# Performance work log

Measured on AMD Instinct MI355X. Metric: run time of the kernel, lower is better.

Reference implementation:

```python
"""Hybrid streaming-encoder trunk: DEPTH layers, each a single pre-RMSNorm mixer sub-layer
with two parallel head groups that read the same normalised input:
  group A: Conformer convolution module (GLU -> causal depthwise conv w=31 -> LayerNorm -> swish)
  group B: Griffin/Hawk RG-LRU (causal depthwise conv w=4 -> real-gated linear recurrence)
Both branches are widened Mamba-style with a SiLU gate path. A single combined input
projection produces every branch stream; the gated branch outputs are concatenated over
head groups and mapped back by a single output projection (which also plays the role of
the Conformer's final pointwise projection for group A's rows). Final RMSNorm at the end.

Inputs:  x (BATCH, SEQ, D_MODEL) float32 plus per-layer parameters stacked on a leading DEPTH axis.
Output:  (BATCH, SEQ, D_MODEL)
"""
import jax, jax.numpy as jnp
from jax import lax

D_MODEL = 2048
BATCH = 1
SEQ = 8192
DEPTH = 4


D_MIX = D_MODEL
D_CONV = D_MIX // 2
D_LRU = D_MIX - D_CONV
CONV_WIDTH = 31
LRU_CONV_WIDTH = 4
LRU_HEADS = 8
LRU_HEAD_DIM = D_LRU // LRU_HEADS
LRU_C = 8.0
D_IN = 2 * D_CONV + D_CONV + D_LRU + D_LRU
RMS_EPS = 1e-6
LN_EPS = 1e-5


def rms_norm(x, g):
    xf = x.astype(jnp.float32)
    y = xf * lax.rsqrt(jnp.mean(xf * xf, axis=-1, keepdims=True) + RMS_EPS)
    return (y * g.astype(jnp.float32)).astype(x.dtype)


def layer_norm(x, g, b):
    xf = x.astype(jnp.float32)
    mu = jnp.mean(xf, axis=-1, keepdims=True)
    xc = xf - mu
    var = jnp.mean(xc * xc, axis=-1, keepdims=True)
    y = xc * lax.rsqrt(var + LN_EPS)
    return (y * g.astype(jnp.float32) + b.astype(jnp.float32)).astype(x.dtype)


def causal_depthwise_conv(x, w, b):
    k = w.shape[0]
    out = lax.conv_general_dilated(
        x, w[:, None, :].astype(x.dtype), window_strides=(1,), padding=[(k - 1, 0)],
        dimension_numbers=("NWC", "WIO", "NWC"), feature_group_count=x.shape[-1])
    return out + b.astype(x.dtype)


def block_diag_linear(x, w, b):
    bsz, s, _ = x.shape
    xh = x.reshape(bsz, s, LRU_HEADS, LRU_HEAD_DIM)
    y = jnp.einsum("bshi,hij->bshj", xh, w.astype(x.dtype))
    return y.reshape(bsz, s, D_LRU) + b.astype(x.dtype)


def conformer_conv_branch(v, gate, dw_w, dw_b, ln_g, ln_b):
    c = v * jax.nn.sigmoid(gate)
    c = causal_depthwise_conv(c, dw_w, dw_b)
    c = layer_norm(c, ln_g, ln_b)
    return jax.nn.silu(c)


def rglru_branch(xl, conv_w, conv_b, wa, ba, wx, bx, lam):
    xc = causal_depthwise_conv(xl, conv_w, conv_b)
    xf = xc.astype(jnp.float32)
    r = jax.nn.sigmoid(block_diag_linear(xc, wa, ba).astype(jnp.float32))
    i = jax.nn.sigmoid(block_diag_linear(xc, wx, bx).astype(jnp.float32))
    log_a = LRU_C * r * jax.nn.log_sigmoid(lam.astype(jnp.float32))
    a = jnp.exp(log_a)
    mult = jnp.sqrt(-jnp.expm1(2.0 * log_a))
    bterm = mult * (i * xf)

    def combine(left, right):
        a1, b1 = left
        a2, b2 = right
        return a1 * a2, a2 * b1 + b2

    _, h = lax.associative_scan(combine, (a, bterm), axis=1)
    return h.astype(xl.dtype)


def setup_inputs(seed: int = 0) -> dict:
    key = jax.random.key(seed)
    ks = jax.random.split(key, 20)
    f32 = jnp.float32
    x = jax.random.normal(ks[0], (BATCH, SEQ, D_MODEL), f32)
    norm_g = 1.0 + 0.02 * jax.random.normal(ks[1], (DEPTH, D_MODEL), f32)
    w_in = jax.random.normal(ks[2], (DEPTH, D_MODEL, D_IN), f32) * D_MODEL ** -0.5
    conv_dw_w = jax.random.normal(ks[3], (DEPTH, CONV_WIDTH, D_CONV), f32) * CONV_WIDTH ** -0.5
    conv_dw_b = 0.02 * jax.random.normal(ks[4], (DEPTH, D_CONV), f32)
    conv_ln_g = 1.0 + 0.02 * jax.random.normal(ks[5], (DEPTH, D_CONV), f32)
    conv_ln_b = 0.02 * jax.random.normal(ks[6], (DEPTH, D_CONV), f32)
    lru_conv_w = jax.random.normal(ks[7], (DEPTH, LRU_CONV_WIDTH, D_LRU), f32) * LRU_CONV_WIDTH ** -0.5
    lru_conv_b = 0.02 * jax.random.normal(ks[8], (DEPTH, D_LRU), f32)
    lru_wa = jax.random.normal(ks[9], (DEPTH, LRU_HEADS, LRU_HEAD_DIM, LRU_HEAD_DIM), f32) * LRU_HEAD_DIM ** -0.5
    lru_ba = 0.02 * jax.random.normal(ks[10], (DEPTH, D_LRU), f32)
    lru_wx = jax.random.normal(ks[11], (DEPTH, LRU_HEADS, LRU_HEAD_DIM, LRU_HEAD_DIM), f32) * LRU_HEAD_DIM ** -0.5
    lru_bx = 0.02 * jax.random.normal(ks[12], (DEPTH, D_LRU), f32)
    a_c = jax.random.uniform(ks[13], (DEPTH, D_LRU), f32, 0.9, 0.999)
    p = a_c ** (1.0 / LRU_C)
    lru_lambda = jnp.log(p) - jnp.log1p(-p)
    w_out = jax.random.normal(ks[14], (DEPTH, D_MIX, D_MODEL), f32) * D_MIX ** -0.5
    final_g = 1.0 + 0.02 * jax.random.normal(ks[15], (D_MODEL,), f32)
    return {"x": x, "norm_g": norm_g, "w_in": w_in,
            "conv_dw_w": conv_dw_w, "conv_dw_b": conv_dw_b, "conv_ln_g": conv_ln_g, "conv_ln_b": conv_ln_b,
            "lru_conv_w": lru_conv_w, "lru_conv_b": lru_conv_b, "lru_wa": lru_wa, "lru_ba": lru_ba,
            "lru_wx": lru_wx, "lru_bx": lru_bx, "lru_lambda": lru_lambda,
            "w_out": w_out, "final_g": final_g}


def reference(x, norm_g, w_in, conv_dw_w, conv_dw_b, conv_ln_g, conv_ln_b,
              lru_conv_w, lru_conv_b, lru_wa, lru_ba, lru_wx, lru_bx, lru_lambda,
              w_out, final_g):
    splits = [D_CONV, 2 * D_CONV, 3 * D_CONV, 3 * D_CONV + D_LRU]
    for l in range(DEPTH):
        h = rms_norm(x, norm_g[l])
        u = jnp.einsum("bsd,de->bse", h, w_in[l].astype(h.dtype))
        glu_v, glu_g, z_conv, x_lru, z_lru = jnp.split(u, splits, axis=-1)
        y_conv = conformer_conv_branch(glu_v, glu_g, conv_dw_w[l], conv_dw_b[l],
                                       conv_ln_g[l], conv_ln_b[l]) * jax.nn.silu(z_conv)
        y_lru = rglru_branch(x_lru, lru_conv_w[l], lru_conv_b[l], lru_wa[l], lru_ba[l],
                             lru_wx[l], lru_bx[l], lru_lambda[l]) * jax.nn.silu(z_lru)
        y = jnp.concatenate([y_conv, y_lru], axis=-1)
        x = x + jnp.einsum("bse,ed->bsd", y, w_out[l].astype(y.dtype))
    return rms_norm(x, final_g)
```

## Files before the change

### kernel.hip

```cpp
#include <hip/hip_runtime.h>
#include <cstdio>
#include <cstdint>

#ifndef MK_ONE_LAUNCH
#define MK_ONE_LAUNCH 1
#endif

#define LAS __attribute__((address_space(3)))
#define GAS __attribute__((address_space(1)))
typedef unsigned short bf16_t;
typedef short bf16x8 __attribute__((ext_vector_type(8)));
typedef float f32x4 __attribute__((ext_vector_type(4)));
typedef float f32x2 __attribute__((ext_vector_type(2)));
typedef unsigned u32x4 __attribute__((ext_vector_type(4)));
typedef unsigned u32x2 __attribute__((ext_vector_type(2)));

constexpr int S = 8192, D = 2048, DEPTH = 4, DC = 1024, DL = 1024, DIN = 5120, NHEAD = 8, HD = 128, CW = 31, LW = 4;
constexpr int UW = 4096;
constexpr float RMS_EPS = 1e-6f, LN_EPS = 1e-5f;
constexpr int NTHREADS = 512, NWAVES = 8;
constexpr int LDS_BYTES = 147456;
constexpr int LCH = 256, NLCH = S / LCH;
constexpr int XROW = 272;
constexpr int CW_BAR = 4096, CW_LRU = 16384;

constexpr size_t MiB = 1u << 20;
constexpr size_t WS_CTL = 0, CTL_ZERO_BYTES = 1 * MiB;
constexpr size_t WS_WINT = 2 * MiB;
constexpr size_t WS_WOUTT = 82 * MiB;
constexpr size_t WS_XB = 114 * MiB;
constexpr size_t WS_U = 146 * MiB;
constexpr size_t WS_Y = 210 * MiB;
constexpr size_t WS_SSQ = 242 * MiB;
constexpr size_t WS_SUM = 243 * MiB;
constexpr size_t WS_WG = 244 * MiB;
constexpr size_t WS_END = 246 * MiB;

__device__ __forceinline__ int opaque_tid(int wave);
#define MAKE_RSRC(p, bytes) __builtin_amdgcn_make_buffer_rsrc((void*)(p), 0, (int)(bytes), 0x00020000)
__device__ __forceinline__ unsigned f2bf(float f) { unsigned u = __builtin_bit_cast(unsigned, f); return (u + 0x7fffu + ((u >> 16) & 1u)) >> 16; }
__device__ __forceinline__ unsigned pk2(float lo, float hi) { return f2bf(lo) | (f2bf(hi) << 16); }
__device__ __forceinline__ float bflo(unsigned w) { return __builtin_bit_cast(float, w << 16); }
__device__ __forceinline__ float bfhi(unsigned w) { return __builtin_bit_cast(float, w & 0xffff0000u); }
__device__ __forceinline__ float u2f(unsigned u) { return __builtin_bit_cast(float, u); }
__device__ __forceinline__ float bf2f(bf16_t b) { return __builtin_bit_cast(float, (unsigned)b << 16); }
__device__ __forceinline__ float sigm(float x) { return 1.f / (1.f + __expf(-x)); }
__device__ __forceinline__ float siluf(float x) { return x * sigm(x); }
__device__ __forceinline__ float wave_sum(float v) {
#pragma unroll
    for (int o = 1; o < 64; o <<= 1) v += __shfl_xor(v, o);
    return v;
}
__device__ __forceinline__ float neg_expm1(float x) {
    float p = 1.f + x * (1.f / 8.f); p = 1.f + x * (1.f / 7.f) * p; p = 1.f + x * (1.f / 6.f) * p; p = 1.f + x * (1.f / 5.f) * p; p = 1.f + x * 0.25f * p; p = 1.f + x * (1.f / 3.f) * p; p = 1.f + x * 0.5f * p;
    const float big = 1.f - __builtin_amdgcn_exp2f(x * 1.44269504089f);
    return x > -0.35f ? -x * p : big;
}
__device__ __forceinline__ float log_sigmoid(float x) { return fminf(x, 0.f) - log1pf(expf(-fabsf(x))); }
__host__ __device__ __forceinline__ int src_col(int np) { if (np < 2048) { const int p = np >> 8, j = np & 255; return j < 128 ? 128 * p + j : 1024 + 128 * p + (j - 128); } return np; }

#define XB_TMO      128
#define XB_XCNT(j)  (256  + 64 * (j))
#define XB_XSUB(j)  (1280 + 64 * (j))
#define XB_XGEN(j)  (2304 + 64 * (j))
#define XB_TOP      3328
#define XB_TOPGEN   3392
#define XCD_BAR_WORDS 3456
#define XB_SPIN_CAP (1u << 18)
__device__ __forceinline__ unsigned xb_ld(unsigned* p)              { return __hip_atomic_load(p, __ATOMIC_RELAXED, __HIP_MEMORY_SCOPE_AGENT); }
__device__ __forceinline__ unsigned xb_add(unsigned* p, unsigned v) { return __hip_atomic_fetch_add(p, v, __ATOMIC_RELAXED, __HIP_MEMORY_SCOPE_AGENT); }
__device__ __forceinline__ unsigned xb_xcc_id() { return (unsigned)__builtin_amdgcn_s_getreg((3 << 11) | 20) & 0xFu; }
#define XB_SPIN(cond, bar) do { unsigned _sp = 0; while (cond) { __builtin_amdgcn_s_sleep(1); \
    if ((++_sp & 255u) == 0u) { if (xb_ld(&(bar)[XB_TMO])) break; if (_sp > XB_SPIN_CAP) { atomicAdd(&(bar)[XB_TMO], 1u); break; } } } } while (0)
struct XcdBarrier { unsigned* bar; unsigned x; volatile LAS unsigned* st; int wave; };
__device__ __forceinline__ XcdBarrier xcd_barrier_post(unsigned* bar, volatile LAS unsigned* st) {
    XcdBarrier b; b.bar = bar; b.x = xb_xcc_id(); b.st = st;
    if (threadIdx.x == 0) (void)xb_add(&bar[XB_XCNT(b.x)], 1u);
    return b;
}
__device__ __forceinline__ void xcd_barrier_complete(unsigned* bar, unsigned x, unsigned& nloc, unsigned& nx) {
    const unsigned G = gridDim.x * gridDim.y * gridDim.z;
    unsigned sum, cnt, mine, sp = 0u;
    for (;;) {
        sum = 0u; cnt = 0u; mine = 0u;
#pragma unroll
        for (unsigned j = 0; j < 16; ++j) { const unsigned c = xb_ld(&bar[XB_XCNT(j)]); sum += c; cnt += (c > 0u) ? 1u : 0u; mine = (j == x) ? c : mine; }
        if (sum == G) break;
        __builtin_amdgcn_s_sleep(1);
        if ((++sp & 255u) == 0u) { if (xb_ld(&bar[XB_TMO])) break; if (sp > XB_SPIN_CAP) { atomicAdd(&bar[XB_TMO], 1u); break; } }
    }
// ... 218 lines not shown
            PG8_WAIT_L(8); PG8_BAR; PG8_WAIT_L(0); PG8_MMA(0, 0, At, B0); PG8_BAR; PG8_SCHED;
            PG8_LDB(B1, 1, 1); PG8_STAGE(PG8_SB(1, 0), b3, voffB);
            PG8_BAR; PG8_WAIT_L(0); PG8_MMA(0, 1, At, B1); PG8_BAR;
            PG8_LDA(At, 1, 1); PG8_STAGE(PG8_SA(1, 0), a3, voffA);
            PG8_BAR; PG8_WAIT_L(0); PG8_MMA(1, 0, At, B0); PG8_BAR; PG8_SCHED;
            PG8_STAGE(PG8_SB(1, 1), b3 + hstep, voffB);
            PG8_WAIT_V(6); PG8_BAR; PG8_MMA(1, 1, At, B1); PG8_BAR;
            }
        }
        if constexpr (ALIGN_EPI) { if (wr == 0) PG8_BAR; }
        if constexpr (!Epi::AFTER_DRAIN) { E(acc, cur, wr, wc, fr, fq, ui); S.done(cur); }
        if (!has_next) break;
#pragma unroll
        for (int a = 0; a < 2; ++a)
#pragma unroll
            for (int b = 0; b < 2; ++b)
#pragma unroll
                for (int m = 0; m < 4; ++m)
#pragma unroll
                    for (int n = 0; n < 2; ++n) acc[a][b][m][n] = (f32x4){0.f, 0.f, 0.f, 0.f};
        cur = nxt; cA = nA; cB = nB; ++ui;
        if constexpr (ALIGN_EPI) { if (wr == 1) PG8_BAR; }
    }
    PG8_WAIT_V(0);
    if constexpr (!ALIGN_EPI) { if (wr == 0) PG8_BAR; }
    PG8_BAR;
    if constexpr (Epi::AFTER_DRAIN) { E.fused(acc, cur, wr, wc, fr, fq, lds, wid, lane); S.done(cur); }
#undef PG8_SA
#undef PG8_SB
#undef PG8_STAGE
#undef PG8_LDA
#undef PG8_LDB
#undef PG8_MMA
#undef PG8_WAIT_V
#undef PG8_WAIT_L
#undef PG8_BAR
#undef PG8_SCHED
}
}

__device__ __forceinline__ int opaque_tid(int wave) { int ln = __builtin_amdgcn_mbcnt_hi(~0u, __builtin_amdgcn_mbcnt_lo(~0u, 0u)); asm volatile("" : "+v"(ln)); return wave * 64 + ln; }
#define PHASE_TID(F) do { const int _t = opaque_tid((F).wave); (F).tid = _t; (F).lane = _t & 63; } while (0)
__device__ __forceinline__ void transpose_item(const float* W, int K, int N, bf16_t* WT, int dst_row0, int src_col0, const float* gk, LAS float* scr, int k0, int lane) {
    f32x4 v[16]; const int r0 = lane >> 4, c4 = (lane & 15) * 4;
    const float* wp = W + (size_t)(k0 + r0) * N + src_col0 + c4;
#pragma unroll
    for (int i = 0; i < 16; ++i) v[i] = *(const f32x4*)(wp + (size_t)(4 * i) * N);
    if (gk) {
#pragma unroll
        for (int i = 0; i < 16; ++i) v[i] = v[i] * gk[k0 + r0 + 4 * i]; }
#pragma unroll
    for (int i = 0; i < 16; ++i) { LAS float* d = scr + (r0 + 4 * i) * 65 + c4; d[0] = v[i][0]; d[1] = v[i][1]; d[2] = v[i][2]; d[3] = v[i][3]; }
    asm volatile("s_waitcnt lgkmcnt(0)" ::: "memory");
    const int c = lane & 7;
#pragma unroll
    for (int j = 0; j < 8; ++j) { const int n = (lane >> 3) + 8 * j; const LAS float* sp = scr + (8 * c) * 65 + n;
        u32x4 o; o.x = pk2(sp[0 * 65], sp[1 * 65]); o.y = pk2(sp[2 * 65], sp[3 * 65]); o.z = pk2(sp[4 * 65], sp[5 * 65]); o.w = pk2(sp[6 * 65], sp[7 * 65]);
        *(u32x4*)(WT + (size_t)(dst_row0 + n) * K + k0 + 8 * c) = o; }
    asm volatile("s_waitcnt lgkmcnt(0)" ::: "memory");
}
__device__ __forceinline__ void p_prologue(Frame& F) {
    PHASE_TID(F);
    LAS float* scr = (LAS float*)(F.lds + F.wave * 17408);
    const int gw = F.bid * NWAVES + F.wave, NGW = F.G * NWAVES;
    constexpr int I_IN = (D / 64) * (DIN / 64), I_OUT = (D / 64) * (D / 64), I_G = NHEAD * 2 * (HD / 64) * (HD / 64), I_L = I_IN + I_OUT + I_G;
    for (int it = gw; it < DEPTH * I_L; it += NGW) {
        const int l = it / I_L; int r = it % I_L;
        if (r >= I_IN + I_OUT) { r -= I_IN + I_OUT; const int hg = r >> 2, kb = (r >> 1) & 1, nb = r & 1, h = hg >> 1, gsel = hg & 1;
            transpose_item((gsel ? F.wx : F.wa) + (size_t)(l * NHEAD + h) * HD * HD, HD, HD, F.WgT + (size_t)((l * NHEAD + h) * 2 + gsel) * HD * HD, 64 * nb, 64 * nb, nullptr, scr, 64 * kb, F.lane);
        } else if (r < I_IN) { const int kb = r / (DIN / 64), nb = r % (DIN / 64);
            transpose_item(F.w_in + (size_t)l * D * DIN, D, DIN, F.WinT + (size_t)l * DIN * D, 64 * nb, src_col(64 * nb), F.norm_g + l * D, scr, 64 * kb, F.lane);
        } else { r -= I_IN; const int kb = r / (D / 64), nb = r % (D / 64);
            transpose_item(F.w_out + (size_t)l * D * D, D, D, F.WoutT + (size_t)l * D * D, 64 * nb, 64 * nb, nullptr, scr, 64 * kb, F.lane); }
    }
    for (int m = gw; m < S; m += NGW) {
        const f32x4* xr = (const f32x4*)(F.x + (size_t)m * D) + F.lane; u32x2* ob = (u32x2*)(F.XB + (size_t)m * D) + F.lane; float s = 0.f;
#pragma unroll
        for (int j = 0; j < 8; ++j) { const f32x4 v = xr[64 * j]; s += (v.x * v.x + v.y * v.y) + (v.z * v.z + v.w * v.w); u32x2 w; w.x = pk2(v.x, v.y); w.y = pk2(v.z, v.w); ob[64 * j] = w; }
        s = wave_sum(s);
        if (F.lane < 32) F.SSQ[F.lane * S + m] = F.lane == 0 ? s : 0.f;
    }
}

template <int NV> __device__ __forceinline__ void block_sum(float (&v)[NV], LAS float* red  , int wave, int lane) {
#pragma unroll
    for (int i = 0; i < NV; ++i) { const float s = wave_sum(v[i]); if (lane == 0) red[i * 8 + wave] = s; }
    __syncthreads();
#pragma unroll
    for (int i = 0; i < NV; ++i) { const LAS f32x4* p = (const LAS f32x4*)(red + i * 8); const f32x4 a = p[0], b = p[1]; v[i] = ((a.x + a.y) + (a.z + a.w)) + ((b.x + b.y) + (b.z + b.w)); }
    __syncthreads();
}
constexpr int CT = 16;
__device__ __forceinline__ void conv_item(Frame& F, int l, int item) {
    LAS unsigned char* cs = F.lds;
    LAS float* red = (LAS float*)(F.lds + 62 * 2048);
    const int t0 = item * 32, c0 = 2 * F.tid;
    {
        const auto rus = MAKE_RSRC(F.U, (size_t)S * UW * 2); const int c16 = F.tid & 127, rb = F.tid >> 7; u32x4 v[16];
#pragma unroll
        for (int i = 0; i < 16; ++i) { const int row = rb + 4 * i, sidx = t0 - 30 + row; v[i] = (u32x4){0u, 0u, 0u, 0u};
            if (row < 62 && sidx >= 0) v[i] = __builtin_bit_cast(u32x4, __builtin_amdgcn_raw_buffer_load_b128(rus, c16 * 16, sidx * (UW * 2), 0)); }
#pragma unroll
        for (int i = 0; i < 16; ++i) { const int row = rb + 4 * i; if (row < 62) *(LAS u32x4*)(cs + row * 2048 + c16 * 16) = v[i]; }
    }
    __syncthreads();
    float w0[31], w1[31];
    const auto rw = MAKE_RSRC(F.cdw_w + (size_t)l * CW * DC, CW * DC * 4);
#pragma unroll
    for (int j = 0; j < 31; ++j) { const f32x2 t = __builtin_bit_cast(f32x2, __builtin_amdgcn_raw_buffer_load_b64(rw, c0 * 4, (30 - j) * DC * 4, 0)); w0[j] = t.x; w1[j] = t.y; }
    const f32x2 bias = *(const f32x2*)(F.cdw_b + l * DC + c0);
    const f32x2 lg = *(const f32x2*)(F.cln_g + l * DC + c0), lb = *(const f32x2*)(F.cln_b + l * DC + c0);
    const auto ru = MAKE_RSRC(F.U, (size_t)S * UW * 2); const auto ry = MAKE_RSRC(F.Y, (size_t)S * D * 2);
#pragma unroll 1
    for (int hb = 0; hb < 32 / CT; ++hb) {
        float a0[CT], a1[CT];
#pragma unroll
        for (int i = 0; i < CT; ++i) { a0[i] = bias.x; a1[i] = bias.y; }
        const LAS unsigned char* cp = cs + (hb * CT) * 2048 + F.tid * 4;
#pragma unroll
        for (int si = 0; si < CT + 30; ++si) {
            const unsigned cw = *(const LAS unsigned*)(cp + si * 2048);
            const float x0 = bflo(cw), x1 = bfhi(cw);
#pragma unroll
            for (int i = 0; i < CT; ++i) { const int j = i + 30 - si; if (j >= 0 && j <= 30) { a0[i] += w0[j] * x0; a1[i] += w1[j] * x1; } }
        }
        float sv[CT];
#pragma unroll
        for (int i = 0; i < CT; ++i) sv[i] = a0[i] + a1[i];
        block_sum<CT>(sv, red, F.wave, F.lane);
#pragma unroll
        for (int i = 0; i < CT; ++i) { const float mean = sv[i] * (1.f / DC); a0[i] -= mean; a1[i] -= mean; sv[i] = a0[i] * a0[i] + a1[i] * a1[i]; }
        block_sum<CT>(sv, red, F.wave, F.lane);
#pragma unroll
        for (int i = 0; i < CT; ++i) {
            const int t = t0 + hb * CT + i;
            const float rstd = 1.f / sqrtf(sv[i] * (1.f / DC) + LN_EPS);
            const unsigned zw = __builtin_amdgcn_raw_buffer_load_b32(ru, (1024 + c0) * 2, t * (UW * 2), 0);
            const float y0 = siluf(a0[i] * rstd * lg.x + lb.x) * bflo(zw), y1 = siluf(a1[i] * rstd * lg.y + lb.y) * bfhi(zw);
            __builtin_amdgcn_raw_buffer_store_b32(pk2(y0, y1), ry, c0 * 2, t * (D * 2), 0);
        }
    }
    __syncthreads();
}
#define DPP_ROW_SHR(x, oldv, d) __builtin_bit_cast(float, __builtin_amdgcn_update_dpp(__builtin_bit_cast(int, (float)(oldv)), __builtin_bit_cast(int, (float)(x)), 0x110 + (d), 0xf, 0xf, false))
#define DPP_ROW_BCAST15(x) __builtin_bit_cast(float, __builtin_amdgcn_update_dpp(0, __builtin_bit_cast(int, (float)(x)), 0x15F, 0xf, 0xf, false))
__device__ __forceinline__ unsigned* lru_flag(Frame& F, int l, int c, int h) { return F.ctl + CW_LRU + 64 * ((l * NLCH + c) * NHEAD + h); }
__device__ __forceinline__ void lru_item(Frame& F, int l, int item) {
    const int c = item >> 3, h = item & 7, t0 = c * LCH, ch0 = h * HD;
    LAS unsigned char* xhi = F.lds; LAS unsigned char* xlo = F.lds + LCH * XROW;
    const int tid = F.tid, lane = F.lane, w = F.wave, fr = lane & 15, fq = lane >> 4;
    const auto ru = MAKE_RSRC(F.U, (size_t)S * UW * 2); const auto ry = MAKE_RSRC(F.Y, (size_t)S * D * 2);
    const int chl = ch0 + 16 * w + 4 * fq;
    const f32x4 vba = *(const f32x4*)(F.ba + l * DL + chl), vbx = *(const f32x4*)(F.bx + l * DL + chl), vlam = *(const f32x4*)(F.lam + l * DL + chl);
    float c8[4];
#pragma unroll
    for (int j = 0; j < 4; ++j) c8[j] = 8.f * log_sigmoid(vlam[j]);
    {
        const int tg = tid >> 4, cg = tid & 15, tb = 8 * tg;
        const float* cw = F.lcw + (size_t)l * LW * DL + ch0 + 8 * cg;
        f32x4 wk[4][2];
#pragma unroll
        for (int k = 0; k < 4; ++k) { wk[k][0] = *(const f32x4*)(cw + (size_t)k * DL); wk[k][1] = *(const f32x4*)(cw + (size_t)k * DL + 4); }
        const f32x4 bb0 = *(const f32x4*)(F.lcb + l * DL + ch0 + 8 * cg), bb1 = *(const f32x4*)(F.lcb + l * DL + ch0 + 8 * cg + 4);
        u32x4 rows[11];
#pragma unroll
        for (int r = 0; r < 11; ++r) { const int sidx = t0 + tb - 3 + r; rows[r] = (u32x4){0u, 0u, 0u, 0u};
            if (sidx >= 0) rows[r] = __builtin_bit_cast(u32x4, __builtin_amdgcn_raw_buffer_load_b128(ru, (2048 + ch0 + 8 * cg) * 2, sidx * (UW * 2), 0)); }
#pragma unroll
        for (int i = 0; i < 8; ++i) {
            f32x4 a0 = bb0, a1 = bb1;
#pragma unroll
            for (int k = 0; k < 4; ++k) { const u32x4 q = rows[i + k];
                a0[0] += wk[k][0][0] * bflo(q.x); a0[1] += wk[k][0][1] * bfhi(q.x); a0[2] += wk[k][0][2] * bflo(q.y); a0[3] += wk[k][0][3] * bfhi(q.y);
                a1[0] += wk[k][1][0] * bflo(q.z); a1[1] += wk[k][1][1] * bfhi(q.z); a1[2] += wk[k][1][2] * bflo(q.w); a1[3] += wk[k][1][3] * bfhi(q.w); }
            u32x4 hi; hi.x = pk2(a0[0], a0[1]); hi.y = pk2(a0[2], a0[3]); hi.z = pk2(a1[0], a1[1]); hi.w = pk2(a1[2], a1[3]);
            u32x4 lo; lo.x = pk2(a0[0] - bflo(hi.x), a0[1] - bfhi(hi.x)); lo.y = pk2(a0[2] - bflo(hi.y), a0[3] - bfhi(hi.y)); lo.z = pk2(a1[0] - bflo(hi.z), a1[1] - bfhi(hi.z)); lo.w = pk2(a1[2] - bflo(hi.w), a1[3] - bfhi(hi.w));
            *(LAS u32x4*)(xhi + (tb + i) * XROW + cg * 16) = hi; *(LAS u32x4*)(xlo + (tb + i) * XROW + cg * 16) = lo; }
    }
    __syncthreads();
    bf16x8 br[4], bi[4];
    { const bf16_t* wg = F.WgT + (size_t)((l * NHEAD + h) * 2) * HD * HD + (size_t)(16 * w + fr) * HD + 8 * fq;
#pragma unroll
      for (int kk = 0; kk < 4; ++kk) { br[kk] = *(const bf16x8*)(wg + 32 * kk); bi[kk] = *(const bf16x8*)(wg + HD * HD + 32 * kk); } }
    float hl[16][4], pc[16][4], HC[4], PC[4];
#pragma unroll
    for (int j = 0; j < 4; ++j) { HC[j] = 0.f; PC[j] = 1.f; }
#pragma unroll
    for (int m = 0; m < 16; ++m) {
        f32x4 ar = (f32x4){0.f, 0.f, 0.f, 0.f}, ai = (f32x4){0.f, 0.f, 0.f, 0.f};
        const LAS unsigned char* rowp = xhi + (16 * m + fr) * XROW;
#pragma unroll
        for (int kk = 0; kk < 4; ++kk) { const bf16x8 a = *(const LAS bf16x8*)(rowp + (32 * kk + 8 * fq) * 2);
            ar = __builtin_amdgcn_mfma_f32_16x16x32_bf16(br[kk], a, ar, 0, 0, 0); ai = __builtin_amdgcn_mfma_f32_16x16x32_bf16(bi[kk], a, ai, 0, 0, 0); }
        const u32x2 qh = *(const LAS u32x2*)(rowp + (16 * w + 4 * fq) * 2), ql = *(const LAS u32x2*)(rowp + LCH * XROW + (16 * w + 4 * fq) * 2);
        const float xcv[4] = {bflo(qh.x) + bflo(ql.x), bfhi(qh.x) + bfhi(ql.x), bflo(qh.y) + bflo(ql.y), bfhi(qh.y) + bfhi(ql.y)};
#pragma unroll
        for (int j = 0; j < 4; ++j) {
            const float r = pg8::fsigm(ar[j] + vba[j]), ig = pg8::fsigm(ai[j] + vbx[j]), la = c8[j] * r;
            float A = __builtin_amdgcn_exp2f(la * 1.44269504089f), B = __builtin_amdgcn_sqrtf(neg_expm1(2.f * la)) * (ig * xcv[j]);
#define LRU_SCAN_STEP(d) { const float ap = DPP_ROW_SHR(A, 1.0f, d), bp = DPP_ROW_SHR(B, 0.0f, d); B = A * bp + B; A = ap * A; }
            LRU_SCAN_STEP(1) LRU_SCAN_STEP(2) LRU_SCAN_STEP(4) LRU_SCAN_STEP(8)
#undef LRU_SCAN_STEP
            hl[m][j] = B + A * HC[j]; pc[m][j] = A * PC[j];
            HC[j] = DPP_ROW_BCAST15(hl[m][j]); PC[j] = DPP_ROW_BCAST15(pc[m][j]);
        }
    }
    if (fr == 15) { unsigned long long* sp = F.SUM + (size_t)(l * NLCH + c) * DL + chl;
#pragma unroll
        for (int j = 0; j < 4; ++j) __hip_atomic_store(sp + j, ((unsigned long long)__builtin_bit_cast(unsigned, HC[j]) << 32) | __builtin_bit_cast(unsigned, PC[j]), __ATOMIC_RELAXED, __HIP_MEMORY_SCOPE_AGENT); }
    asm volatile("s_waitcnt vmcnt(0)" ::: "memory");
    __syncthreads();
    if (tid == 0) __hip_atomic_store(lru_flag(F, l, c, h), 1u, __ATOMIC_RELAXED, __HIP_MEMORY_SCOPE_AGENT);
    float Hin[4] = {0.f, 0.f, 0.f, 0.f};
    if (c > 0) {
        if (w == 0) {
            unsigned* fp = lru_flag(F, l, lane < c ? lane : 0, h); unsigned spins = 0;
            for (;;) { const unsigned v = __hip_atomic_load(fp, __ATOMIC_RELAXED, __HIP_MEMORY_SCOPE_AGENT); if (__all(v != 0u)) break; __builtin_amdgcn_s_sleep(2); if (++spins > (1u << 20)) break; }
            __builtin_amdgcn_fence(__ATOMIC_ACQUIRE, "agent");
            asm volatile("s_waitcnt vmcnt(0)" ::: "memory");
        }
        __syncthreads();
        const unsigned long long* sp = F.SUM + (size_t)(l * NLCH) * DL + chl;
        u32x4 q[2][2];
#pragma unroll
        for (int g = 0; g < 2; ++g) { const int cc = fr + 16 * g; q[g][0] = (u32x4){0x3f800000u, 0u, 0x3f800000u, 0u}; q[g][1] = q[g][0];
            if (cc < c) { q[g][0] = *(const u32x4*)(sp + (size_t)cc * DL); q[g][1] = *(const u32x4*)(sp + (size_t)cc * DL + 2); } }
#pragma unroll
        for (int j = 0; j < 4; ++j) { float Hq[2];
#pragma unroll
            for (int g = 0; g < 2; ++g) { const u32x4 qq = q[g][j >> 1]; float A = (j & 1) ? u2f(qq.z) : u2f(qq.x), B = (j & 1) ? u2f(qq.w) : u2f(qq.y);
#define LRU_SCAN_STEP(d) { const float ap = DPP_ROW_SHR(A, 1.0f, d), bp = DPP_ROW_SHR(B, 0.0f, d); B = A * bp + B; A = ap * A; }
                LRU_SCAN_STEP(1) LRU_SCAN_STEP(2) LRU_SCAN_STEP(4) LRU_SCAN_STEP(8)
#undef LRU_SCAN_STEP
                const float At = DPP_ROW_BCAST15(A), Bt = DPP_ROW_BCAST15(B);
                Hq[g] = g == 0 ? Bt : At * Hq[0] + Bt; }
            Hin[j] = Hq[1]; }
    }
    const int vo_u = (fr * UW + 3072 + chl) * 2, vo_y = (fr * D + DC + chl) * 2;
#pragma unroll
    for (int m = 0; m < 16; ++m) { const int trow = t0 + 16 * m;
        const u32x2 zq = __builtin_bit_cast(u32x2, __builtin_amdgcn_raw_buffer_load_b64(ru, vo_u, trow * (UW * 2), 0));
        const float y0 = (hl[m][0] + pc[m][0] * Hin[0]) * bflo(zq.x), y1 = (hl[m][1] + pc[m][1] * Hin[1]) * bfhi(zq.x), y2 = (hl[m][2] + pc[m][2] * Hin[2]) * bflo(zq.y), y3 = (hl[m][3] + pc[m][3] * Hin[3]) * bfhi(zq.y);
        u32x2 o; o.x = pk2(y0, y1); o.y = pk2(y2, y3);
        __builtin_amdgcn_raw_buffer_store_b64(o, ry, vo_y, trow * (D * 2), 0); }
    __syncthreads();
}
__device__ __forceinline__ void p_mix(Frame& F, int l) {
    PHASE_TID(F);
    constexpr int NCONV = S / 32, NLRU = NLCH * NHEAD;
    for (int it = F.bid; it < NLRU; it += F.G) { PHASE_TID(F); lru_item(F, l, it); }
    for (int it = F.bid; it < NCONV; it += F.G) { PHASE_TID(F); conv_item(F, l, it); }
}
__device__ __forceinline__ void p_final(Frame& F) {
    PHASE_TID(F);
    const int gw = F.bid * NWAVES + F.wave, NGW = F.G * NWAVES;
    for (int m = gw; m < S; m += NGW) {
        float ss = 0.f;
#pragma unroll
        for (int p = 0; p < 32; ++p) ss += F.SSQ[p * S + m];
        const float rstd = 1.f / sqrtf(ss * (1.f / D) + RMS_EPS);
        f32x4* orow = (f32x4*)(F.out + (size_t)m * D) + F.lane; const f32x4* gr = (const f32x4*)F.final_g + F.lane;
#pragma unroll
        for (int j = 0; j < 8; ++j) orow[64 * j] = orow[64 * j] * rstd * gr[64 * j];
    }
}

constexpr int PH_PER_LAYER = 3, NPH = 1 + DEPTH * PH_PER_LAYER + 1;
struct Args { const float* in[16]; float* out; unsigned char* ws; int ph_lo, ph_hi; };
__global__ void __launch_bounds__(NTHREADS, 2) mk_fwd(Args a) {
    extern __shared__ __attribute__((aligned(16))) unsigned char lds_raw[];
    Frame F;
    F.lds = (LAS unsigned char*)lds_raw;
    F.wave = __builtin_amdgcn_readfirstlane(threadIdx.x >> 6); F.tid = threadIdx.x; F.lane = F.tid & 63; F.bid = blockIdx.x; F.G = gridDim.x;
    F.x = a.in[0]; F.norm_g = a.in[1]; F.w_in = a.in[2]; F.cdw_w = a.in[3]; F.cdw_b = a.in[4]; F.cln_g = a.in[5]; F.cln_b = a.in[6]; F.lcw = a.in[7]; F.lcb = a.in[8];
    F.wa = a.in[9]; F.ba = a.in[10]; F.wx = a.in[11]; F.bx = a.in[12]; F.lam = a.in[13]; F.w_out = a.in[14]; F.final_g = a.in[15]; F.out = a.out;
    unsigned char* ws = a.ws;
    F.WinT = (bf16_t*)(ws + WS_WINT); F.WoutT = (bf16_t*)(ws + WS_WOUTT); F.XB = (bf16_t*)(ws + WS_XB); F.U = (bf16_t*)(ws + WS_U); F.Y = (bf16_t*)(ws + WS_Y);
    F.SSQ = (float*)(ws + WS_SSQ); F.SUM = (unsigned long long*)(ws + WS_SUM); F.WgT = (bf16_t*)(ws + WS_WG); F.ctl = (unsigned*)(ws + WS_CTL);
    volatile LAS unsigned* bst = (volatile LAS unsigned*)(F.lds + LDS_BYTES - 64);
    if (F.tid < 16) bst[F.tid] = 0u;
    __syncthreads();
    XcdBarrier bar; bar.bar = (unsigned*)(ws + WS_CTL) + CW_BAR; bar.x = 0; bar.st = bst;
    if (MK_ONE_LAUNCH) bar = xcd_barrier_post((unsigned*)(ws + WS_CTL) + CW_BAR, bst);
    bar.wave = F.wave;
#ifndef PROBE_DUP
#define PROBE_DUP 0
#endif
    for (int ph = a.ph_lo; ph < a.ph_hi; ++ph) {
      const int jj = (ph == 0 || ph == NPH - 1) ? -1 : (ph - 1) % PH_PER_LAYER;
      const int reps = ((PROBE_DUP & 1) && ph == 0) || ((PROBE_DUP & 2) && jj == 0) || ((PROBE_DUP & 4) && jj == 1) ? 2 : 1;
      for (int rep = 0; rep < reps; ++rep) {
        if (rep) xcd_barrier(bar);
        if (ph == 0) p_prologue(F);
        else if (ph == NPH - 1) p_final(F);
        else { const int l = (ph - 1) / PH_PER_LAYER, j = (ph - 1) % PH_PER_LAYER;
            if (j == 0) { pg8::Gemm g{F.XB, F.WinT + (size_t)l * DIN * D, S, DIN, D}; pg8::OrderRstd Sd; Sd.init(S, DIN, F.G, F.bid); Sd.ssq = F.SSQ; Sd.rtab = (LAS float*)(F.lds + pg8::RTAB_OFF); Sd.wave = F.wave;
                pg8::EpiIn E{F.U, (const LAS float*)(F.lds + pg8::RTAB_OFF)};
                pg8::gemm_phase<pg8::EpiIn, pg8::OrderRstd, true, true>(F.lds, g, Sd, E, F.wave); }
            else if (j == 1) p_mix(F, l);
            else { pg8::Gemm g{F.Y, F.WoutT + (size_t)l * D * D, S, D, D}; pg8::StaticOrder Sd; Sd.init(S, D, F.G, F.bid);
                pg8::EpiOut E{l == 0 ? F.x : F.out, F.out, F.XB, F.SSQ};
                pg8::gemm_phase<pg8::EpiOut, pg8::StaticOrder, true, true>(F.lds, g, Sd, E, F.wave); }
        }
      }
        if (ph + 1 < a.ph_hi) xcd_barrier(bar);
    }
}

extern "C" void kernel_launch(void* const* d_in, const int* in_sizes, int n_in, void* d_out, int out_size, void* d_ws, size_t ws_size, hipStream_t stream) {
    static int grid = 0;
    if (grid == 0) {
        if (n_in != 16 || in_sizes[0] != S * D || out_size != S * D || ws_size < WS_END) { fprintf(stderr, "kernel_launch: unexpected shapes (n_in %d, in0 %d, out %d, ws %zu)\n", n_in, n_in > 0 ? in_sizes[0] : -1, out_size, ws_size); grid = -1; return; }
        int dev = 0, cus = 0, per_cu = 0;
        if (hipGetDevice(&dev) != hipSuccess || hipDeviceGetAttribute(&cus, hipDeviceAttributeMultiprocessorCount, dev) != hipSuccess) { grid = -1; return; }
        if (hipFuncSetAttribute((const void*)mk_fwd, hipFuncAttributeMaxDynamicSharedMemorySize, LDS_BYTES) != hipSuccess) { fprintf(stderr, "kernel_launch: hipFuncSetAttribute failed\n"); grid = -1; return; }
        if (hipOccupancyMaxActiveBlocksPerMultiprocessor(&per_cu, (const void*)mk_fwd, NTHREADS, LDS_BYTES) != hipSuccess || per_cu < 1) fprintf(stderr, "kernel_launch: occupancy query says %d per CU\n", per_cu);
        (void)hipGetLastError();
        grid = cus;
    }
    if (grid < 0) return;
    (void)hipMemsetAsync((char*)d_ws + WS_CTL, 0, CTL_ZERO_BYTES, stream);
    Args a{};
    for (int i = 0; i < 16; ++i) a.in[i] = (const float*)d_in[i];
    a.out = (float*)d_out; a.ws = (unsigned char*)d_ws;
#if MK_ONE_LAUNCH
    a.ph_lo = 0; a.ph_hi = NPH;
    hipLaunchKernelGGL(mk_fwd, dim3(grid), dim3(NTHREADS), LDS_BYTES, stream, a);
#else
    for (int ph = 0; ph < NPH; ++ph) { a.ph_lo = ph; a.ph_hi = ph + 1; hipLaunchKernelGGL(mk_fwd, dim3(grid), dim3(NTHREADS), LDS_BYTES, stream, a); }
#endif
}
```

Baseline: 1.504 ms.

## Overlap loads and batch reductions in conv and LRU mix items

```diff
diff --git a/kernel.hip b/kernel.hip
--- a/kernel.hip
+++ b/kernel.hip
@@ -6,6 +6,9 @@
 #define MK_ONE_LAUNCH 1
 #endif
 
+#ifndef PROBE_DUP
+#define PROBE_DUP 0
+#endif
 #define LAS __attribute__((address_space(3)))
 #define GAS __attribute__((address_space(1)))
 typedef unsigned short bf16_t;
@@ -390,9 +393,31 @@
     }
 }
 
+#define DPP_MOV(x, ctrl) __builtin_bit_cast(float, __builtin_amdgcn_update_dpp(0, __builtin_bit_cast(int, (float)(x)), (ctrl), 0xf, 0xf, true))
 template <int NV> __device__ __forceinline__ void block_sum(float (&v)[NV], LAS float* red  , int wave, int lane) {
 #pragma unroll
-    for (int i = 0; i < NV; ++i) { const float s = wave_sum(v[i]); if (lane == 0) red[i * 8 + wave] = s; }
+    for (int i = 0; i < NV; ++i) v[i] += DPP_MOV(v[i], 0x128);
+#pragma unroll
+    for (int i = 0; i < NV; ++i) v[i] += DPP_MOV(v[i], 0x124);
+#pragma unroll
+    for (int i = 0; i < NV; ++i) v[i] += DPP_MOV(v[i], 0x4E);
+#pragma unroll
+    for (int i = 0; i < NV; ++i) v[i] += DPP_MOV(v[i], 0xB1);
+    __builtin_amdgcn_sched_barrier(0);
+    float t[NV];
+#pragma unroll
+    for (int i = 0; i < NV; ++i) t[i] = __shfl_xor(v[i], 16);
+#pragma unroll
+    for (int i = 0; i < NV; ++i) v[i] += t[i];
+    __builtin_amdgcn_sched_barrier(0);
+#pragma unroll
+    for (int i = 0; i < NV; ++i) t[i] = __shfl_xor(v[i], 32);
+#pragma unroll
+    for (int i = 0; i < NV; ++i) v[i] += t[i];
+    __builtin_amdgcn_sched_barrier(0);
+    if (lane == 0) {
+#pragma unroll
+        for (int i = 0; i < NV; ++i) red[i * 8 + wave] = v[i]; }
     __syncthreads();
 #pragma unroll
     for (int i = 0; i < NV; ++i) { const LAS f32x4* p = (const LAS f32x4*)(red + i * 8); const f32x4 a = p[0], b = p[1]; v[i] = ((a.x + a.y) + (a.z + a.w)) + ((b.x + b.y) + (b.z + b.w)); }
@@ -403,35 +428,49 @@
     LAS unsigned char* cs = F.lds;
     LAS float* red = (LAS float*)(F.lds + 62 * 2048);
     const int t0 = item * 32, c0 = 2 * F.tid;
-    {
-        const auto rus = MAKE_RSRC(F.U, (size_t)S * UW * 2); const int c16 = F.tid & 127, rb = F.tid >> 7; u32x4 v[16];
-#pragma unroll
-        for (int i = 0; i < 16; ++i) { const int row = rb + 4 * i, sidx = t0 - 30 + row; v[i] = (u32x4){0u, 0u, 0u, 0u};
-            if (row < 62 && sidx >= 0) v[i] = __builtin_bit_cast(u32x4, __builtin_amdgcn_raw_buffer_load_b128(rus, c16 * 16, sidx * (UW * 2), 0)); }
-#pragma unroll
-        for (int i = 0; i < 16; ++i) { const int row = rb + 4 * i; if (row < 62) *(LAS u32x4*)(cs + row * 2048 + c16 * 16) = v[i]; }
-    }
-    __syncthreads();
-    float w0[31], w1[31];
+    const auto rus = MAKE_RSRC(F.U, (size_t)S * UW * 2); const int c16 = F.tid & 127, rb = F.tid >> 7; u32x4 v[16];
+#pragma unroll
+    for (int i = 0; i < 16; ++i) { const int row = rb + 4 * i, sidx = t0 - 30 + row; v[i] = (u32x4){0u, 0u, 0u, 0u};
+        if (row < 62 && sidx >= 0) v[i] = __builtin_bit_cast(u32x4, __builtin_amdgcn_raw_buffer_load_b128(rus, c16 * 16, sidx * (UW * 2), 0)); }
+    f32x2 wv[31];
     const auto rw = MAKE_RSRC(F.cdw_w + (size_t)l * CW * DC, CW * DC * 4);
 #pragma unroll
-    for (int j = 0; j < 31; ++j) { const f32x2 t = __builtin_bit_cast(f32x2, __builtin_amdgcn_raw_buffer_load_b64(rw, c0 * 4, (30 - j) * DC * 4, 0)); w0[j] = t.x; w1[j] = t.y; }
+    for (int j = 0; j < 31; ++j) wv[j] = __builtin_bit_cast(f32x2, __builtin_amdgcn_raw_buffer_load_b64(rw, c0 * 4, (30 - j) * DC * 4, 0));
     const f32x2 bias = *(const f32x2*)(F.cdw_b + l * DC + c0);
     const f32x2 lg = *(const f32x2*)(F.cln_g + l * DC + c0), lb = *(const f32x2*)(F.cln_b + l * DC + c0);
     const auto ru = MAKE_RSRC(F.U, (size_t)S * UW * 2); const auto ry = MAKE_RSRC(F.Y, (size_t)S * D * 2);
+    unsigned zwq[32];
+#pragma unroll
+    for (int i = 0; i < 32; ++i) zwq[i] = __builtin_amdgcn_raw_buffer_load_b32(ru, (1024 + c0) * 2, (t0 + i) * (UW * 2), 0);
+#pragma unroll
+    for (int i = 0; i < 16; ++i) { const int row = rb + 4 * i; if (row < 62) *(LAS u32x4*)(cs + row * 2048 + c16 * 16) = v[i]; }
+    __syncthreads();
 #pragma unroll 1
-    for (int hb = 0; hb < 32 / CT; ++hb) {
+    for (int hb_ = 0; hb_ < ((PROBE_DUP & 64) ? 2 : 1) * (32 / CT); ++hb_) { const int hb = hb_ % (32 / CT);
+        f32x2 acc[CT];
+#pragma unroll
+        for (int i = 0; i < CT; ++i) acc[i] = bias;
+        const LAS unsigned char* cp = cs + (hb * CT) * 2048 + F.tid * 4;
+        unsigned cwq[CT + 30];
+#pragma unroll
+        for (int si = 0; si < CT + 30; ++si) cwq[si] = *(const LAS unsigned*)(cp + si * 2048);
+        static_assert(CT + 30 == 46, "operand lists below");
+        asm volatile("" : "+v"(cwq[0]), "+v"(cwq[1]), "+v"(cwq[2]), "+v"(cwq[3]), "+v"(cwq[4]), "+v"(cwq[5]), "+v"(cwq[6]), "+v"(cwq[7]), "+v"(cwq[8]), "+v"(cwq[9]), "+v"(cwq[10]), "+v"(cwq[11]), "+v"(cwq[12]), "+v"(cwq[13]), "+v"(cwq[14]), "+v"(cwq[15]));
+        asm volatile("" : "+v"(cwq[16]), "+v"(cwq[17]), "+v"(cwq[18]), "+v"(cwq[19]), "+v"(cwq[20]), "+v"(cwq[21]), "+v"(cwq[22]), "+v"(cwq[23]), "+v"(cwq[24]), "+v"(cwq[25]), "+v"(cwq[26]), "+v"(cwq[27]), "+v"(cwq[28]), "+v"(cwq[29]), "+v"(cwq[30]), "+v"(cwq[31]));
+        asm volatile("" : "+v"(cwq[32]), "+v"(cwq[33]), "+v"(cwq[34]), "+v"(cwq[35]), "+v"(cwq[36]), "+v"(cwq[37]), "+v"(cwq[38]), "+v"(cwq[39]), "+v"(cwq[40]), "+v"(cwq[41]), "+v"(cwq[42]), "+v"(cwq[43]), "+v"(cwq[44]), "+v"(cwq[45]));
+#pragma unroll
+        for (int si = 0; si < CT + 30; ++si) {
+            const unsigned cw = cwq[si];
+            const f32x2 xv = (f32x2){bflo(cw), bfhi(cw)};
+#pragma unroll
+            for (int i = 0; i < CT; ++i) { const int j = i + 30 - si; if (j >= 0 && j <= 30) acc[i] = wv[j] * xv + acc[i]; }
+            static_assert(CT == 16, "operand list below");
+            asm volatile("" : "+v"(acc[0]), "+v"(acc[1]), "+v"(acc[2]), "+v"(acc[3]), "+v"(acc[4]), "+v"(acc[5]), "+v"(acc[6]), "+v"(acc[7]),
+                              "+v"(acc[8]), "+v"(acc[9]), "+v"(acc[10]), "+v"(acc[11]), "+v"(acc[12]), "+v"(acc[13]), "+v"(acc[14]), "+v"(acc[15]));
+        }
         float a0[CT], a1[CT];
 #pragma unroll
-        for (int i = 0; i < CT; ++i) { a0[i] = bias.x; a1[i] = bias.y; }
-        const LAS unsigned char* cp = cs + (hb * CT) * 2048 + F.tid * 4;
-#pragma unroll
-        for (int si = 0; si < CT + 30; ++si) {
-            const unsigned cw = *(const LAS unsigned*)(cp + si * 2048);
-            const float x0 = bflo(cw), x1 = bfhi(cw);
-#pragma unroll
-            for (int i = 0; i < CT; ++i) { const int j = i + 30 - si; if (j >= 0 && j <= 30) { a0[i] += w0[j] * x0; a1[i] += w1[j] * x1; } }
-        }
+        for (int i = 0; i < CT; ++i) { a0[i] = acc[i].x; a1[i] = acc[i].y; }
         float sv[CT];
 #pragma unroll
         for (int i = 0; i < CT; ++i) sv[i] = a0[i] + a1[i];
@@ -442,9 +481,10 @@
 #pragma unroll
         for (int i = 0; i < CT; ++i) {
             const int t = t0 + hb * CT + i;
-            const float rstd = 1.f / sqrtf(sv[i] * (1.f / DC) + LN_EPS);
-            const unsigned zw = __builtin_amdgcn_raw_buffer_load_b32(ru, (1024 + c0) * 2, t * (UW * 2), 0);
-            const float y0 = siluf(a0[i] * rstd * lg.x + lb.x) * bflo(zw), y1 = siluf(a1[i] * rstd * lg.y + lb.y) * bfhi(zw);
+            const float rstd = __builtin_amdgcn_rsqf(sv[i] * (1.f / DC) + LN_EPS);
+            const unsigned zw = hb ? zwq[CT + i] : zwq[i];
+            const float n0 = a0[i] * rstd * lg.x + lb.x, n1 = a1[i] * rstd * lg.y + lb.y;
+            const float y0 = n0 * pg8::fsigm(n0) * bflo(zw), y1 = n1 * pg8::fsigm(n1) * bfhi(zw);
             __builtin_amdgcn_raw_buffer_store_b32(pk2(y0, y1), ry, c0 * 2, t * (D * 2), 0);
         }
     }
@@ -463,6 +503,10 @@
     float c8[4];
 #pragma unroll
     for (int j = 0; j < 4; ++j) c8[j] = 8.f * log_sigmoid(vlam[j]);
+    bf16x8 br[4], bi[4];
+    { const bf16_t* wg = F.WgT + (size_t)((l * NHEAD + h) * 2) * HD * HD + (size_t)(16 * w + fr) * HD + 8 * fq;
+#pragma unroll
+      for (int kk = 0; kk < 4; ++kk) { br[kk] = *(const bf16x8*)(wg + 32 * kk); bi[kk] = *(const bf16x8*)(wg + HD * HD + 32 * kk); } }
     {
         const int tg = tid >> 4, cg = tid & 15, tb = 8 * tg;
         const float* cw = F.lcw + (size_t)l * LW * DL + ch0 + 8 * cg;
@@ -486,10 +530,6 @@
             *(LAS u32x4*)(xhi + (tb + i) * XROW + cg * 16) = hi; *(LAS u32x4*)(xlo + (tb + i) * XROW + cg * 16) = lo; }
     }
     __syncthreads();
-    bf16x8 br[4], bi[4];
-    { const bf16_t* wg = F.WgT + (size_t)((l * NHEAD + h) * 2) * HD * HD + (size_t)(16 * w + fr) * HD + 8 * fq;
-#pragma unroll
-      for (int kk = 0; kk < 4; ++kk) { br[kk] = *(const bf16x8*)(wg + 32 * kk); bi[kk] = *(const bf16x8*)(wg + HD * HD + 32 * kk); } }
     float hl[16][4], pc[16][4], HC[4], PC[4];
 #pragma unroll
     for (int j = 0; j < 4; ++j) { HC[j] = 0.f; PC[j] = 1.f; }
@@ -502,17 +542,27 @@
             ar = __builtin_amdgcn_mfma_f32_16x16x32_bf16(br[kk], a, ar, 0, 0, 0); ai = __builtin_amdgcn_mfma_f32_16x16x32_bf16(bi[kk], a, ai, 0, 0, 0); }
         const u32x2 qh = *(const LAS u32x2*)(rowp + (16 * w + 4 * fq) * 2), ql = *(const LAS u32x2*)(rowp + LCH * XROW + (16 * w + 4 * fq) * 2);
         const float xcv[4] = {bflo(qh.x) + bflo(ql.x), bfhi(qh.x) + bfhi(ql.x), bflo(qh.y) + bflo(ql.y), bfhi(qh.y) + bfhi(ql.y)};
+        float Aj[4], Bj[4];
 #pragma unroll
         for (int j = 0; j < 4; ++j) {
             const float r = pg8::fsigm(ar[j] + vba[j]), ig = pg8::fsigm(ai[j] + vbx[j]), la = c8[j] * r;
-            float A = __builtin_amdgcn_exp2f(la * 1.44269504089f), B = __builtin_amdgcn_sqrtf(neg_expm1(2.f * la)) * (ig * xcv[j]);
-#define LRU_SCAN_STEP(d) { const float ap = DPP_ROW_SHR(A, 1.0f, d), bp = DPP_ROW_SHR(B, 0.0f, d); B = A * bp + B; A = ap * A; }
-            LRU_SCAN_STEP(1) LRU_SCAN_STEP(2) LRU_SCAN_STEP(4) LRU_SCAN_STEP(8)
+            Aj[j] = __builtin_amdgcn_exp2f(la * 1.44269504089f); Bj[j] = __builtin_amdgcn_sqrtf(neg_expm1(2.f * la)) * (ig * xcv[j]); }
+#define LRU_PIN asm volatile("" : "+v"(Aj[0]), "+v"(Aj[1]), "+v"(Aj[2]), "+v"(Aj[3]), "+v"(Bj[0]), "+v"(Bj[1]), "+v"(Bj[2]), "+v"(Bj[3]))
+#define LRU_SCAN_STEP(d) { float ap[4], bp[4]; \
+            _Pragma("unroll") for (int j = 0; j < 4; ++j) { ap[j] = DPP_ROW_SHR(Aj[j], 1.0f, d); bp[j] = DPP_ROW_SHR(Bj[j], 0.0f, d); } \
+            _Pragma("unroll") for (int j = 0; j < 4; ++j) { Bj[j] = Aj[j] * bp[j] + Bj[j]; Aj[j] = ap[j] * Aj[j]; } LRU_PIN; }
+        LRU_PIN; LRU_SCAN_STEP(1) LRU_SCAN_STEP(2) LRU_SCAN_STEP(4) LRU_SCAN_STEP(8)
 #undef LRU_SCAN_STEP
-            hl[m][j] = B + A * HC[j]; pc[m][j] = A * PC[j];
-            HC[j] = DPP_ROW_BCAST15(hl[m][j]); PC[j] = DPP_ROW_BCAST15(pc[m][j]);
-        }
-    }
+#undef LRU_PIN
+#pragma unroll
+        for (int j = 0; j < 4; ++j) { hl[m][j] = Bj[j] + Aj[j] * HC[j]; pc[m][j] = Aj[j] * PC[j]; }
+#pragma unroll
+        for (int j = 0; j < 4; ++j) { HC[j] = DPP_ROW_BCAST15(hl[m][j]); PC[j] = DPP_ROW_BCAST15(pc[m][j]); }
+    }
+    const int vo_u = (fr * UW + 3072 + chl) * 2, vo_y = (fr * D + DC + chl) * 2;
+    u32x2 zq[16];
+#pragma unroll
+    for (int m = 0; m < 16; ++m) zq[m] = __builtin_bit_cast(u32x2, __builtin_amdgcn_raw_buffer_load_b64(ru, vo_u, (t0 + 16 * m) * (UW * 2), 0));
     if (fr == 15) { unsigned long long* sp = F.SUM + (size_t)(l * NLCH + c) * DL + chl;
 #pragma unroll
         for (int j = 0; j < 4; ++j) __hip_atomic_store(sp + j, ((unsigned long long)__builtin_bit_cast(unsigned, HC[j]) << 32) | __builtin_bit_cast(unsigned, PC[j]), __ATOMIC_RELAXED, __HIP_MEMORY_SCOPE_AGENT); }
@@ -544,11 +594,9 @@
                 Hq[g] = g == 0 ? Bt : At * Hq[0] + Bt; }
             Hin[j] = Hq[1]; }
     }
-    const int vo_u = (fr * UW + 3072 + chl) * 2, vo_y = (fr * D + DC + chl) * 2;
-#pragma unroll
-    for (int m = 0; m < 16; ++m) { const int trow = t0 + 16 * m;
-        const u32x2 zq = __builtin_bit_cast(u32x2, __builtin_amdgcn_raw_buffer_load_b64(ru, vo_u, trow * (UW * 2), 0));
-        const float y0 = (hl[m][0] + pc[m][0] * Hin[0]) * bflo(zq.x), y1 = (hl[m][1] + pc[m][1] * Hin[1]) * bfhi(zq.x), y2 = (hl[m][2] + pc[m][2] * Hin[2]) * bflo(zq.y), y3 = (hl[m][3] + pc[m][3] * Hin[3]) * bfhi(zq.y);
+#pragma unroll
+    for (int m = 0; m < 16; ++m) { const int trow = t0 + 16 * m; const unsigned zx = zq[m].x, zy = zq[m].y;
+        const float y0 = (hl[m][0] + pc[m][0] * Hin[0]) * bflo(zx), y1 = (hl[m][1] + pc[m][1] * Hin[1]) * bfhi(zx), y2 = (hl[m][2] + pc[m][2] * Hin[2]) * bflo(zy), y3 = (hl[m][3] + pc[m][3] * Hin[3]) * bfhi(zy);
         u32x2 o; o.x = pk2(y0, y1); o.y = pk2(y2, y3);
         __builtin_amdgcn_raw_buffer_store_b64(o, ry, vo_y, trow * (D * 2), 0); }
     __syncthreads();
@@ -556,7 +604,9 @@
 __device__ __forceinline__ void p_mix(Frame& F, int l) {
     PHASE_TID(F);
     constexpr int NCONV = S / 32, NLRU = NLCH * NHEAD;
+    for (int rep = 0; rep < ((PROBE_DUP & 8) ? 2 : 1); ++rep)
     for (int it = F.bid; it < NLRU; it += F.G) { PHASE_TID(F); lru_item(F, l, it); }
+    for (int rep = 0; rep < ((PROBE_DUP & 16) ? 2 : 1); ++rep)
     for (int it = F.bid; it < NCONV; it += F.G) { PHASE_TID(F); conv_item(F, l, it); }
 }
 __device__ __forceinline__ void p_final(Frame& F) {
@@ -591,9 +641,6 @@
     XcdBarrier bar; bar.bar = (unsigned*)(ws + WS_CTL) + CW_BAR; bar.x = 0; bar.st = bst;
     if (MK_ONE_LAUNCH) bar = xcd_barrier_post((unsigned*)(ws + WS_CTL) + CW_BAR, bst);
     bar.wave = F.wave;
-#ifndef PROBE_DUP
-#define PROBE_DUP 0
-#endif
     for (int ph = a.ph_lo; ph < a.ph_hi; ++ph) {
       const int jj = (ph == 0 || ph == NPH - 1) ? -1 : (ph - 1) % PH_PER_LAYER;
       const int reps = ((PROBE_DUP & 1) && ph == 0) || ((PROBE_DUP & 2) && jj == 0) || ((PROBE_DUP & 4) && jj == 1) ? 2 : 1;
```

Measured after the change: 1.448 ms. -3.7%, faster.
